# Kernel optimization log

Measured on AMD Instinct MI355X. Metric: run time of the kernel, lower is better.

The kernel has to match this reference:

```python
"""Hybrid post-norm (DeepNorm) decoder block with two parallel token mixers merged by learned sigmoid gates.

One layer: x <- LayerNorm(alpha * x + W_out( sum_i sigmoid(g_i(x)) * P_i(branch_i(x)) )).
  branch A: S5-style complex-diagonal SSM (64 groups x 16 channels, 64-dim complex state per group),
            ZOH discretisation, associative scan over positions, y = Re(C s) + D u, GLU, times SiLU gate.
  branch B: sliding-window (128) grouped-query attention (16 q heads / 4 kv heads, head_dim 64) with
            learned per-head sinks and a shared T5 relative-position bias, in banded 128-query blocks,
            times SiLU gate.
Inputs : x (BATCH, SEQ, D_MODEL) float32 plus parameters (per-layer ones carry a leading DEPTH axis).
Output : (BATCH, SEQ, D_MODEL).
"""
import math
import jax, jax.numpy as jnp
from jax import lax

D_MODEL = 2048
BATCH = 4
SEQ = 8192
DEPTH = 1

D_SSM = 1024
SSM_GROUP = 16
N_SSM_GROUPS = D_SSM // SSM_GROUP
SSM_STATE = 64
DT_MIN = 0.001
DT_MAX = 0.1
N_Q_HEADS = 16
N_KV_HEADS = 4
HEAD_DIM = 64
Q_PER_KV = N_Q_HEADS // N_KV_HEADS
D_ATTN = N_Q_HEADS * HEAD_DIM
D_KV = N_KV_HEADS * HEAD_DIM
WINDOW = 128
BLOCK = 128
N_BUCKETS = 32
MAX_DISTANCE = 128
N_BRANCHES = 2
D_IN = D_SSM + D_SSM + D_ATTN + D_KV + D_KV + D_ATTN + N_BRANCHES * D_MODEL
DEEPNORM_ALPHA = (2.0 * DEPTH) ** 0.25
DEEPNORM_BETA = (8.0 * DEPTH) ** -0.25
LN_EPS = 1e-5
NEG_INF = -1e30


def _split_columns(proj):
    sizes = (D_SSM, D_SSM, D_ATTN, D_KV, D_KV, D_ATTN, N_BRANCHES * D_MODEL)
    points = []
    acc = 0
    for s in sizes[:-1]:
        acc += s
        points.append(acc)
    return jnp.split(proj, points, axis=-1)


def _layer_norm(x, gain, bias):
    xf = x.astype(jnp.float32)
    mu = jnp.mean(xf, axis=-1, keepdims=True)
    var = jnp.mean(jnp.square(xf - mu), axis=-1, keepdims=True)
    y = (xf - mu) * lax.rsqrt(var + LN_EPS) * gain.astype(jnp.float32) + bias.astype(jnp.float32)
    return y.astype(x.dtype)


def _t5_causal_bucket(dist):
    max_exact = N_BUCKETS // 2
    is_small = dist < max_exact
    d = jnp.maximum(dist, 1).astype(jnp.float32)
    large = max_exact + (jnp.log(d / max_exact) / math.log(MAX_DISTANCE / max_exact)
                         * (N_BUCKETS - max_exact)).astype(jnp.int32)
    large = jnp.minimum(large, N_BUCKETS - 1)
    return jnp.where(is_small, dist, large)


def _band_bias_and_mask(rel_bias_table, n_blocks):
    i = jnp.arange(BLOCK)[:, None]
    j = jnp.arange(2 * BLOCK)[None, :]
    dist = BLOCK + i - j
    band_ok = (dist >= 0) & (dist < WINDOW)
    bucket = _t5_causal_bucket(jnp.clip(dist, 0, None))
    bias = rel_bias_table.astype(jnp.float32)[bucket]
    bias = jnp.transpose(bias, (2, 0, 1)).reshape(N_KV_HEADS, Q_PER_KV, BLOCK, 2 * BLOCK)
    n = jnp.arange(n_blocks)[:, None, None]
    key_abs = n * BLOCK - BLOCK + j[None]
    mask = band_ok[None] & (key_abs >= 0)
    return bias, mask[None, :, None, None]


def _sliding_window_gqa(q, k, v, sinks, rel_bias_table):
    b, s, _ = q.shape
    nb = s // BLOCK
    q = q.reshape(b, nb, BLOCK, N_KV_HEADS, Q_PER_KV, HEAD_DIM)

    def band(t):
        t = t.reshape(b, s, N_KV_HEADS, HEAD_DIM)
        t = jnp.pad(t, ((0, 0), (BLOCK, 0), (0, 0), (0, 0))).reshape(b, nb + 1, BLOCK, N_KV_HEADS, HEAD_DIM)
        return jnp.concatenate([t[:, :-1], t[:, 1:]], axis=2)

    kb, vb = band(k), band(v)
    bias, mask = _band_bias_and_mask(rel_bias_table, nb)
    logits = jnp.einsum("bnqkgd,bnskd->bnkgqs", q, kb).astype(jnp.float32) * (HEAD_DIM ** -0.5)
    logits = jnp.where(mask, logits + bias, NEG_INF)
    sink = sinks.astype(jnp.float32).reshape(N_KV_HEADS, Q_PER_KV)[None, None, :, :, None, None]
    m = jnp.maximum(jnp.max(logits, axis=-1, keepdims=True), sink)
    p = jnp.exp(logits - m)
    p = p / (jnp.sum(p, axis=-1, keepdims=True) + jnp.exp(sink - m))
    out = jnp.einsum("bnkgqs,bnskd->bnqkgd", p.astype(vb.dtype), vb)
    return out.reshape(b, s, D_ATTN)


def _s5_scan_op(e1, e2):
    a1, b1 = e1
    a2, b2 = e2
    return a1 * a2, a2 * b1 + b2


def _s5_ssm(u, lam_re, lam_im, b_re, b_im, c_re, c_im, d_skip, log_step):
    b, s, _ = u.shape
    f32 = jnp.float32
    step = jnp.exp(log_step.astype(f32))[:, None]
    lam = lax.complex(lam_re.astype(f32), lam_im.astype(f32))
    lam_bar = jnp.exp(lam * step)
    b_cplx = lax.complex(b_re.astype(f32), b_im.astype(f32))
    b_bar = ((lam_bar - 1.0) / lam)[..., None] * b_cplx
    ug = u.astype(f32).reshape(b, s, N_SSM_GROUPS, SSM_GROUP)
    bu = lax.complex(jnp.einsum("bsgh,gph->sbgp", ug, jnp.real(b_bar)),
                     jnp.einsum("bsgh,gph->sbgp", ug, jnp.imag(b_bar)))
    a = jnp.broadcast_to(lam_bar[None, None], (s, 1, N_SSM_GROUPS, SSM_STATE))
    _, states = lax.associative_scan(_s5_scan_op, (a, bu), axis=0)
    y = (jnp.einsum("sbgp,ghp->bsgh", jnp.real(states), c_re.astype(f32))
         - jnp.einsum("sbgp,ghp->bsgh", jnp.imag(states), c_im.astype(f32)))
    y = y + d_skip.astype(f32).reshape(N_SSM_GROUPS, SSM_GROUP) * ug
    return y.reshape(b, s, D_SSM)


def setup_inputs(seed: int = 0) -> dict:
    key = jax.random.key(seed)
    ks = jax.random.split(key, 20)
    f32 = jnp.float32
    x = jax.random.normal(ks[0], (BATCH, SEQ, D_MODEL), f32)
    w_in = jax.random.normal(ks[1], (DEPTH, D_MODEL, D_IN), f32) * D_MODEL ** -0.5
    n_idx = jnp.arange(SSM_STATE, dtype=f32)
    ssm_lambda_re = -0.5 + 0.01 * jax.random.normal(ks[2], (DEPTH, N_SSM_GROUPS, SSM_STATE), f32)
    ssm_lambda_im = math.pi * n_idx + 0.01 * jax.random.normal(ks[3], (DEPTH, N_SSM_GROUPS, SSM_STATE), f32)
    ssm_b_re = jax.random.normal(ks[4], (DEPTH, N_SSM_GROUPS, SSM_STATE, SSM_GROUP), f32) * (2.0 * SSM_GROUP) ** -0.5
    ssm_b_im = jax.random.normal(ks[5], (DEPTH, N_SSM_GROUPS, SSM_STATE, SSM_GROUP), f32) * (2.0 * SSM_GROUP) ** -0.5
    ssm_c_re = jax.random.normal(ks[6], (DEPTH, N_SSM_GROUPS, SSM_GROUP, SSM_STATE), f32) * SSM_STATE ** -0.5
    ssm_c_im = jax.random.normal(ks[7], (DEPTH, N_SSM_GROUPS, SSM_GROUP, SSM_STATE), f32) * SSM_STATE ** -0.5
    ssm_d = jax.random.normal(ks[8], (DEPTH, D_SSM), f32)
    ssm_log_step = jax.random.uniform(ks[9], (DEPTH, N_SSM_GROUPS), f32,
                                      minval=math.log(DT_MIN), maxval=math.log(DT_MAX))
    w_glu = jax.random.normal(ks[10], (DEPTH, D_SSM, 2 * D_SSM), f32) * D_SSM ** -0.5
    attn_sinks = jax.random.normal(ks[11], (DEPTH, N_Q_HEADS), f32)
    rel_bias_table = 0.5 * jax.random.normal(ks[12], (N_BUCKETS, N_Q_HEADS), f32)
    w_branch_ssm = jax.random.normal(ks[13], (DEPTH, D_SSM, D_MODEL), f32) * D_SSM ** -0.5 * DEEPNORM_BETA
    w_branch_attn = jax.random.normal(ks[14], (DEPTH, D_ATTN, D_MODEL), f32) * D_ATTN ** -0.5 * DEEPNORM_BETA
    w_out = jax.random.normal(ks[15], (DEPTH, D_MODEL, D_MODEL), f32) * D_MODEL ** -0.5 * DEEPNORM_BETA
    ln_gain = 1.0 + 0.02 * jax.random.normal(ks[16], (DEPTH, D_MODEL), f32)
    ln_bias = 0.02 * jax.random.normal(ks[17], (DEPTH, D_MODEL), f32)
    return {"x": x, "w_in": w_in, "ssm_lambda_re": ssm_lambda_re, "ssm_lambda_im": ssm_lambda_im,
            "ssm_b_re": ssm_b_re, "ssm_b_im": ssm_b_im, "ssm_c_re": ssm_c_re, "ssm_c_im": ssm_c_im,
            "ssm_d": ssm_d, "ssm_log_step": ssm_log_step, "w_glu": w_glu, "attn_sinks": attn_sinks,
            "rel_bias_table": rel_bias_table, "w_branch_ssm": w_branch_ssm, "w_branch_attn": w_branch_attn,
            "w_out": w_out, "ln_gain": ln_gain, "ln_bias": ln_bias}


def reference(x, w_in, ssm_lambda_re, ssm_lambda_im, ssm_b_re, ssm_b_im, ssm_c_re, ssm_c_im,
              ssm_d, ssm_log_step, w_glu, attn_sinks, rel_bias_table, w_branch_ssm, w_branch_attn,
              w_out, ln_gain, ln_bias):
    for layer in range(DEPTH):
        proj = jnp.einsum("bsd,de->bse", x, w_in[layer])
        u_ssm, z_ssm, q, k, v, z_attn, gate_logits = _split_columns(proj)

        y_ssm = _s5_ssm(u_ssm, ssm_lambda_re[layer], ssm_lambda_im[layer], ssm_b_re[layer], ssm_b_im[layer],
                        ssm_c_re[layer], ssm_c_im[layer], ssm_d[layer], ssm_log_step[layer])
        glu_in = jax.nn.gelu(y_ssm, approximate=False)
        glu_a, glu_b = jnp.split(jnp.einsum("bsc,ce->bse", glu_in, w_glu[layer].astype(jnp.float32)), 2, axis=-1)
        h_ssm = (glu_a * jax.nn.sigmoid(glu_b)).astype(x.dtype) * jax.nn.silu(z_ssm)

        h_attn = _sliding_window_gqa(q, k, v, attn_sinks[layer], rel_bias_table) * jax.nn.silu(z_attn)

        gates = jax.nn.sigmoid(gate_logits.astype(jnp.float32)).astype(x.dtype)
        gate_ssm, gate_attn = jnp.split(gates, 2, axis=-1)
        merged = (gate_ssm * jnp.einsum("bsc,cd->bsd", h_ssm, w_branch_ssm[layer])
                  + gate_attn * jnp.einsum("bsc,cd->bsd", h_attn, w_branch_attn[layer]))
        out = jnp.einsum("bsd,de->bse", merged, w_out[layer])

        x = _layer_norm(DEEPNORM_ALPHA * x + out.astype(x.dtype), ln_gain[layer], ln_bias[layer])
    return x
```

## Files before the change

### kernel.hip

```cpp
#include <hip/hip_runtime.h>
#include <hip/hip_cooperative_groups.h>
#include <cstdio>
#include <cstdint>
namespace cg = cooperative_groups;

#ifndef MK_N_LAUNCHES
#define MK_N_LAUNCHES 1
#endif

constexpr int BATCH = 4, SEQ = 8192, DM = 2048, M = BATCH * SEQ;
constexpr int D_SSM = 1024, NG = 64, GRP = 16, NST = 64;
constexpr int NQH = 16, NKVH = 4, HD = 64, D_ATTN = 1024, D_KV = 256;
constexpr int D_IN = 8704;
constexpr float LN_EPS = 1e-5f;
constexpr float LOG2E = 1.4426950408889634f;
#define DEEPNORM_ALPHA 1.189207115002721f

namespace pg8 {
#define PG8_LAS __attribute__((address_space(3)))
typedef unsigned short bf16_t;
typedef short bf16x8 __attribute__((ext_vector_type(8)));
typedef float f32x4 __attribute__((ext_vector_type(4)));
typedef unsigned u32x4 __attribute__((ext_vector_type(4)));
constexpr int BM = 256, BK = 64, HALF = 128, HTB = HALF * BK * 2, STAGE_BYTES = 8 * HTB, NXCD = 8, WGM = 8;
// ... 164 lines not shown
        if (wr == 1) PG8_BAR;
        PG8_WAIT_V(2); PG8_BAR;
        PG8_STAGE(PG8_SB(1, 0), cB + kstepB, voffB); PG8_STAGE(PG8_SA(1, 0), cA + kstepA, voffA); PG8_STAGE(PG8_SB(1, 1), cB + hstepB + kstepB, voffB);
        PG8_WAIT_V(6); PG8_BAR;
    } else {
        PG8_STAGE(PG8_SB(0, 0), cB, voffB); PG8_STAGE(PG8_SA(0, 0), cA, voffA); PG8_STAGE(PG8_SB(0, 1), cB + hstepB, voffB); PG8_STAGE(PG8_SA(0, 1), cA + hstepA, voffA);
        if (wr == 1) PG8_BAR;
        PG8_WAIT_V(4); PG8_BAR;
        PG8_STAGE(PG8_SB(1, 0), cB + kstepB, voffB); PG8_STAGE(PG8_SA(1, 0), cA + kstepA, voffA); PG8_STAGE(PG8_SB(1, 1), cB + hstepB + kstepB, voffB);
        PG8_WAIT_V(6); PG8_BAR;
    }
    for (;;) {
        const bool has_next = S.next(ui + 1, nxt);
        const char* nA = has_next ? PG8_TILEA(nxt.pm) : cA; const char* nB = has_next ? (const char*)g.Bt + (size_t)nxt.pn * tstepB : cB;
        for (int t = 0; t < nt; t += 2) {
            const bool last = (t == nt - 2);
            const char* a1 = cA + (size_t)(t + 1) * kstepA;
            const char* a2 = last ? nA : cA + (size_t)(t + 2) * kstepA; const char* b2 = last ? nB : cB + (size_t)(t + 2) * kstepB;
            const char* a3 = a2 + kstepA; const char* b3 = b2 + kstepB;
            if (last && has_next) S.a_ready(nxt);
            if constexpr (SP2) {
            PG8_LDB(B0, 0, 0); PG8_LDB(B1, 0, 1); PG8_SCHED; PG8_LDA(At, 0, 0); PG8_STAGE(PG8_SA(1, 1), a1 + hstepA, voffA);
            PG8_WAIT_V(8); PG8_WAIT_L(0); PG8_BAR; PG8_MMA(0, 0, At, B0); PG8_MMA(0, 1, At, B1); PG8_BAR; PG8_SCHED;
            PG8_LDA(At, 0, 1); PG8_STAGE(PG8_SB(0, 0), b2, voffB); PG8_STAGE(PG8_SB(0, 1), b2 + hstepB, voffB); PG8_STAGE(PG8_SA(0, 0), a2, voffA);
            PG8_WAIT_V(8); PG8_WAIT_L(0); PG8_BAR; PG8_MMA(1, 0, At, B0); PG8_MMA(1, 1, At, B1); PG8_BAR; PG8_SCHED;
            PG8_LDB(B0, 1, 0); PG8_LDB(B1, 1, 1); PG8_SCHED; PG8_LDA(At, 1, 0); PG8_STAGE(PG8_SA(0, 1), a2 + hstepA, voffA);
            PG8_WAIT_V(8); PG8_WAIT_L(0); PG8_BAR; PG8_MMA(0, 0, At, B0); PG8_MMA(0, 1, At, B1); PG8_BAR; PG8_SCHED;
            PG8_LDA(At, 1, 1); PG8_STAGE(PG8_SB(1, 0), b3, voffB); PG8_STAGE(PG8_SB(1, 1), b3 + hstepB, voffB); PG8_STAGE(PG8_SA(1, 0), a3, voffA);
            PG8_WAIT_V(8); PG8_WAIT_L(0); PG8_BAR; PG8_MMA(1, 0, At, B0); PG8_MMA(1, 1, At, B1); PG8_BAR; PG8_SCHED;
            } else {
            PG8_LDB(B0, 0, 0); PG8_SCHED; PG8_LDA(At, 0, 0); PG8_STAGE(PG8_SA(1, 1), a1 + hstepA, voffA);
            PG8_WAIT_L(8); PG8_BAR; PG8_WAIT_L(0); PG8_MMA(0, 0, At, B0); PG8_BAR; PG8_SCHED;
            PG8_LDB(B1, 0, 1); PG8_STAGE(PG8_SB(0, 0), b2, voffB);
            PG8_BAR; PG8_WAIT_L(0); PG8_MMA(0, 1, At, B1); PG8_BAR;
            PG8_LDA(At, 0, 1); PG8_STAGE(PG8_SA(0, 0), a2, voffA);
            PG8_BAR; PG8_WAIT_L(0); PG8_MMA(1, 0, At, B0); PG8_BAR; PG8_SCHED;
            PG8_STAGE(PG8_SB(0, 1), b2 + hstepB, voffB);
            PG8_WAIT_V(6); PG8_BAR; PG8_MMA(1, 1, At, B1); PG8_BAR;
            PG8_LDB(B0, 1, 0); PG8_SCHED; PG8_LDA(At, 1, 0); PG8_STAGE(PG8_SA(0, 1), a2 + hstepA, voffA);
            PG8_WAIT_L(8); PG8_BAR; PG8_WAIT_L(0); PG8_MMA(0, 0, At, B0); PG8_BAR; PG8_SCHED;
            PG8_LDB(B1, 1, 1); PG8_STAGE(PG8_SB(1, 0), b3, voffB);
            PG8_BAR; PG8_WAIT_L(0); PG8_MMA(0, 1, At, B1); PG8_BAR;
            PG8_LDA(At, 1, 1); PG8_STAGE(PG8_SA(1, 0), a3, voffA);
            PG8_BAR; PG8_WAIT_L(0); PG8_MMA(1, 0, At, B0); PG8_BAR; PG8_SCHED;
            PG8_STAGE(PG8_SB(1, 1), b3 + hstepB, voffB);
            PG8_WAIT_V(6); PG8_BAR; PG8_MMA(1, 1, At, B1); PG8_BAR;
            }
        }
        if constexpr (ALIGN_EPI) { if (wr == 0) PG8_BAR; }
        if constexpr (!Epi::AFTER_DRAIN) { E(acc, cur, wr, wc, fr, fq); S.done(cur); }
        if (!has_next) break;
#pragma unroll
        for (int a = 0; a < 2; ++a)
#pragma unroll
            for (int b = 0; b < 2; ++b)
#pragma unroll
                for (int m = 0; m < 4; ++m)
#pragma unroll
                    for (int n = 0; n < 2; ++n) acc[a][b][m][n] = (f32x4){0.f, 0.f, 0.f, 0.f};
        cur = nxt; cA = nA; cB = nB; ++ui;
        if constexpr (ALIGN_EPI) { if (wr == 1) PG8_BAR; }
    }
    PG8_WAIT_V(0);
    if constexpr (!ALIGN_EPI) { if (wr == 0) PG8_BAR; }
    PG8_BAR;
#undef PG8_TILEA
#undef PG8_SA
#undef PG8_SB
#undef PG8_STAGE
#undef PG8_LDA
#undef PG8_LDB
#undef PG8_MMA
#undef PG8_WAIT_V
#undef PG8_WAIT_L
#undef PG8_BAR
#undef PG8_SCHED
}
}

constexpr int NWAVES = 8;
constexpr int N_PHASES = 8;
constexpr size_t MiB = 1u << 20;
constexpr size_t WS_CTL = 0;
constexpr size_t WS_BIAS = 64 * 1024;
constexpr size_t WS_WIN = 1 * MiB;
constexpr size_t WS_WGLU = 36 * MiB;
constexpr size_t WS_WBS = 40 * MiB, WS_WBA = 44 * MiB;
constexpr size_t WS_WOUT = 48 * MiB;
constexpr size_t WS_XB = 64 * MiB;
constexpr size_t WS_U = 192 * MiB;
constexpr size_t WS_ZS = 256 * MiB;
constexpr size_t WS_Q = 320 * MiB;
constexpr size_t WS_K = 384 * MiB, WS_V = 400 * MiB;
constexpr size_t WS_ZA = 416 * MiB;
constexpr size_t WS_GS = 480 * MiB, WS_GA = 608 * MiB;
constexpr size_t WS_Y = 736 * MiB;
constexpr size_t WS_HA = 800 * MiB;
constexpr size_t WS_TTAB = 56 * MiB;
constexpr size_t WS_FTAB = 57 * MiB;
constexpr size_t WS_AL = 61 * MiB;
constexpr size_t WS_GTAB = 864 * MiB;
constexpr size_t WS_END = 868 * MiB;

constexpr int RING_BYTES = 131072, LDS_BYTES = 147456;

#define GAS __attribute__((address_space(1)))
#define LAS __attribute__((address_space(3)))
typedef unsigned short bf16;
typedef unsigned v4u __attribute__((ext_vector_type(4)));
typedef float f32x4 __attribute__((ext_vector_type(4)));
#define LDS_WAIT() asm volatile("s_waitcnt lgkmcnt(0)" ::: "memory")
__device__ __forceinline__ unsigned f2bf(float f) { unsigned u = __builtin_bit_cast(unsigned, f); return (u + 0x7fffu + ((u >> 16) & 1u)) >> 16; }
__device__ __forceinline__ unsigned pk2(float lo, float hi) { return f2bf(lo) | (f2bf(hi) << 16); }
__device__ __forceinline__ float bf2f(unsigned short h) { return __uint_as_float(((unsigned)h) << 16); }

__device__ __forceinline__ void p0_transpose_item(const float* W, int K, int N, bf16* WT, int k0, int n0, int wt_row0, LAS float* scr, int lane) {
#pragma unroll 8
    for (int i = 0; i < 32; ++i) { const int kk = 2 * i + (lane >> 5); scr[kk * 33 + (lane & 31)] = W[(size_t)(k0 + kk) * N + n0 + (lane & 31)]; }
    LDS_WAIT(); asm volatile("" ::: "memory");
    const int c = lane & 7;
#pragma unroll
    for (int j = 0; j < 4; ++j) { const int n = (lane >> 3) + 8 * j; const LAS float* s = scr + (8 * c) * 33 + n;
        v4u o; o.x = pk2(s[0 * 33], s[1 * 33]); o.y = pk2(s[2 * 33], s[3 * 33]); o.z = pk2(s[4 * 33], s[5 * 33]); o.w = pk2(s[6 * 33], s[7 * 33]);
        *(GAS v4u*)(WT + (size_t)(wt_row0 + n) * K + k0 + 8 * c) = o; }
    LDS_WAIT(); asm volatile("" ::: "memory");
}

__device__ __forceinline__ int t5_bucket(int dist) {
    if (dist < 16) return dist;
    const float d = (float)dist;
    int large = 16 + (int)(logf(d / 16.0f) / logf(8.0f) * 16.0f);
    return large < 31 ? large : 31;
}

struct Args { const float* in[18]; float* out; unsigned char* ws; int ph_lo, ph_hi; };

__device__ __forceinline__ void ssm_simple_unit(const Args& a, int unit, int lane) {
    const int b = unit >> 6, g = unit & 63, p = lane;
    const float* lam_re = a.in[2]; const float* lam_im = a.in[3]; const float* b_re = a.in[4]; const float* b_im = a.in[5];
    const float* c_re = a.in[6]; const float* c_im = a.in[7]; const float* dsk = a.in[8]; const float* lstep = a.in[9];
    const float step = expf(lstep[g]);
    const float lr = lam_re[g * 64 + p], li = lam_im[g * 64 + p];
    const float mag = expf(lr * step); float sn, cs; sincosf(li * step, &sn, &cs);
    const float ar = mag * cs, ai = mag * sn;
    const float nr = ar - 1.0f, ni = ai, den = lr * lr + li * li;
    const float fr = (nr * lr + ni * li) / den, fi = (ni * lr - nr * li) / den;
    float bbr[16], bbi[16], cr[16], ci[16], dd[16];
#pragma unroll
    for (int h = 0; h < 16; ++h) { const float br = b_re[(g * 64 + p) * 16 + h], bi = b_im[(g * 64 + p) * 16 + h];
        bbr[h] = fr * br - fi * bi; bbi[h] = fr * bi + fi * br;
        cr[h] = c_re[(g * 16 + h) * 64 + p]; ci[h] = c_im[(g * 16 + h) * 64 + p]; dd[h] = dsk[g * 16 + h]; }
    const bf16* U = (const bf16*)(a.ws + WS_U) + (size_t)(b * 64 + g) * 8192 * 16;
    bf16* Y = (bf16*)(a.ws + WS_Y) + (size_t)(b * 64 + g) * 8192 * 16;
    const int hown = 8 * (lane & 1) + 4 * ((lane >> 1) & 1) + 2 * ((lane >> 2) & 1) + ((lane >> 3) & 1);
    float sr = 0.f, si = 0.f;
    for (int t = 0; t < 8192; ++t) {
        const v4u u0 = *(const v4u*)(U + (size_t)t * 16), u1 = *(const v4u*)(U + (size_t)t * 16 + 8);
        float u[16] = {pg8::bf_lo(u0.x), pg8::bf_hi(u0.x), pg8::bf_lo(u0.y), pg8::bf_hi(u0.y), pg8::bf_lo(u0.z), pg8::bf_hi(u0.z), pg8::bf_lo(u0.w), pg8::bf_hi(u0.w),
                       pg8::bf_lo(u1.x), pg8::bf_hi(u1.x), pg8::bf_lo(u1.y), pg8::bf_hi(u1.y), pg8::bf_lo(u1.z), pg8::bf_hi(u1.z), pg8::bf_lo(u1.w), pg8::bf_hi(u1.w)};
        float bur = 0.f, bui = 0.f;
#pragma unroll
        for (int h = 0; h < 16; ++h) { bur += bbr[h] * u[h]; bui += bbi[h] * u[h]; }
        const float nsr = ar * sr - ai * si + bur, nsi = ar * si + ai * sr + bui; sr = nsr; si = nsi;
        float z[16];
#pragma unroll
        for (int h = 0; h < 16; ++h) z[h] = cr[h] * sr - ci[h] * si;
#pragma unroll
        for (int i = 0; i < 8; ++i) { const bool up = (lane & 1) != 0; const float send = up ? z[i] : z[i + 8], keep = up ? z[i + 8] : z[i]; z[i] = keep + __shfl_xor(send, 1); }
#pragma unroll
        for (int i = 0; i < 4; ++i) { const bool up = (lane & 2) != 0; const float send = up ? z[i] : z[i + 4], keep = up ? z[i + 4] : z[i]; z[i] = keep + __shfl_xor(send, 2); }
#pragma unroll
        for (int i = 0; i < 2; ++i) { const bool up = (lane & 4) != 0; const float send = up ? z[i] : z[i + 2], keep = up ? z[i + 2] : z[i]; z[i] = keep + __shfl_xor(send, 4); }
        { const bool up = (lane & 8) != 0; const float send = up ? z[0] : z[1], keep = up ? z[1] : z[0]; z[0] = keep + __shfl_xor(send, 8); }
        float tot = z[0]; tot += __shfl_xor(tot, 16); tot += __shfl_xor(tot, 32);
        float uo = 0.f, dv = 0.f;
#pragma unroll
        for (int h = 0; h < 16; ++h) { if (h == hown) { uo = u[h]; dv = dd[h]; } }
        const float y = tot + dv * uo;
        if (lane < 16) Y[(size_t)t * 16 + hown] = (bf16)f2bf(pg8::gelu_f(y));
    }
}

__device__ __forceinline__ void attn_simple_item(const Args& a, int item) {
    const int row = item >> 4, h = item & 15, kvh = h >> 2, t = row & 8191;
    const bf16* Q = (const bf16*)(a.ws + WS_Q); const bf16* Kb = (const bf16*)(a.ws + WS_K); const bf16* Vb = (const bf16*)(a.ws + WS_V);
    const bf16* ZA = (const bf16*)(a.ws + WS_ZA); bf16* HA = (bf16*)(a.ws + WS_HA);
    const float* biasd = (const float*)(a.ws + WS_BIAS) + h * 128;
    float q[64], o[64];
#pragma unroll
    for (int c = 0; c < 8; ++c) { const v4u w = *(const v4u*)(Q + (size_t)row * 1024 + h * 64 + c * 8);
        q[c * 8 + 0] = pg8::bf_lo(w.x); q[c * 8 + 1] = pg8::bf_hi(w.x); q[c * 8 + 2] = pg8::bf_lo(w.y); q[c * 8 + 3] = pg8::bf_hi(w.y);
        q[c * 8 + 4] = pg8::bf_lo(w.z); q[c * 8 + 5] = pg8::bf_hi(w.z); q[c * 8 + 6] = pg8::bf_lo(w.w); q[c * 8 + 7] = pg8::bf_hi(w.w); }
#pragma unroll
    for (int d = 0; d < 64; ++d) o[d] = 0.f;
    float mx = a.in[11][h] * LOG2E, l = 1.0f;
    const int nd = t < 127 ? t : 127;
    for (int dist = 0; dist <= nd; ++dist) {
        const size_t kr = (size_t)(row - dist) * 256 + kvh * 64;
        float s = 0.f;
#pragma unroll
        for (int c = 0; c < 8; ++c) { const v4u w = *(const v4u*)(Kb + kr + c * 8);
            s += q[c * 8 + 0] * pg8::bf_lo(w.x) + q[c * 8 + 1] * pg8::bf_hi(w.x) + q[c * 8 + 2] * pg8::bf_lo(w.y) + q[c * 8 + 3] * pg8::bf_hi(w.y)
               + q[c * 8 + 4] * pg8::bf_lo(w.z) + q[c * 8 + 5] * pg8::bf_hi(w.z) + q[c * 8 + 6] * pg8::bf_lo(w.w) + q[c * 8 + 7] * pg8::bf_hi(w.w); }
        s += biasd[dist];
        const float mn = fmaxf(mx, s), sc = exp2f(mx - mn), pr = exp2f(s - mn);
        l = l * sc + pr; mx = mn;
#pragma unroll
        for (int c = 0; c < 8; ++c) { const v4u w = *(const v4u*)(Vb + kr + c * 8);
            o[c * 8 + 0] = o[c * 8 + 0] * sc + pr * pg8::bf_lo(w.x); o[c * 8 + 1] = o[c * 8 + 1] * sc + pr * pg8::bf_hi(w.x);
            o[c * 8 + 2] = o[c * 8 + 2] * sc + pr * pg8::bf_lo(w.y); o[c * 8 + 3] = o[c * 8 + 3] * sc + pr * pg8::bf_hi(w.y);
            o[c * 8 + 4] = o[c * 8 + 4] * sc + pr * pg8::bf_lo(w.z); o[c * 8 + 5] = o[c * 8 + 5] * sc + pr * pg8::bf_hi(w.z);
            o[c * 8 + 6] = o[c * 8 + 6] * sc + pr * pg8::bf_lo(w.w); o[c * 8 + 7] = o[c * 8 + 7] * sc + pr * pg8::bf_hi(w.w); }
    }
    const float rl = 1.0f / l;
#pragma unroll
    for (int c = 0; c < 8; ++c) { const size_t off = (size_t)row * 1024 + h * 64 + c * 8; const v4u z = *(const v4u*)(ZA + off);
        v4u w; w.x = pk2(o[c * 8 + 0] * rl * pg8::bf_lo(z.x), o[c * 8 + 1] * rl * pg8::bf_hi(z.x)); w.y = pk2(o[c * 8 + 2] * rl * pg8::bf_lo(z.y), o[c * 8 + 3] * rl * pg8::bf_hi(z.y));
// ... 145 lines not shown
    for (int idx = tid; idx < 4 * 192; idx += 512) { const int hl = idx / 192, e = idx - hl * 192, dist = e - 32;
        ((LAS float*)(L + BT))[idx] = (dist >= 0 && dist < 128) ? ((const float*)(ws + WS_BIAS))[(kvh * 4 + hl) * 128 + dist] : -1e30f; }
    __syncthreads();
    const int hl = wave >> 1, hq = kvh * 4 + hl, ql = lane & 31, hh = lane >> 5;
    const float sink2 = a.in[11][hq] * LOG2E;
    const LAS float* bt = (const LAS float*)(L + BT) + hl * 192;
    const unsigned vbase = (unsigned)(uintptr_t)(L + VL);
    for (int qi = 0; qi < 2; ++qi) {
        const int qt = 2 * (wave & 1) + qi;
        const size_t qrow = row0 + 32 * qt + ql;
        bf16x8_t qf[4];
#pragma unroll
        for (int ks = 0; ks < 4; ++ks) qf[ks] = *(const bf16x8_t*)(Q + qrow * 1024 + hq * 64 + 16 * ks + 8 * hh);
        f32x16 s[5];
#pragma unroll
        for (int t5 = 0; t5 < 5; ++t5) { const int kt = qt + t5;
            if (nb == 0 && kt < 4) {
#pragma unroll
                for (int i = 0; i < 16; ++i) s[t5][i] = -1e30f;
            } else {
#pragma unroll
                for (int i = 0; i < 16; ++i) { const int keyl = (i & 3) + 8 * (i >> 2) + 4 * hh; s[t5][i] = bt[160 - 32 * t5 + ql - keyl]; }
                const int key = 32 * kt + ql;
#pragma unroll
                for (int ks = 0; ks < 4; ++ks) { const bf16x8_t Kf = *(const LAS bf16x8_t*)(L + KL + key * 128 + (((2 * ks + hh) ^ ((key >> 1) & 7)) << 4));
                    s[t5] = __builtin_amdgcn_mfma_f32_32x32x16_bf16(Kf, qf[ks], s[t5], 0, 0, 0); }
            } }
        float mx = s[0][0];
#pragma unroll
        for (int t5 = 0; t5 < 5; ++t5)
#pragma unroll
            for (int i = 0; i < 16; ++i) mx = fmaxf(mx, s[t5][i]);
        mx = fmaxf(mx, __shfl_xor(mx, 32)); mx = fmaxf(mx, sink2);
        float ls = 0.f;
#pragma unroll
        for (int t5 = 0; t5 < 5; ++t5)
#pragma unroll
            for (int i = 0; i < 16; ++i) { const float p = __builtin_amdgcn_exp2f(s[t5][i] - mx); s[t5][i] = p; ls += p; }
        ls += __shfl_xor(ls, 32); ls += __builtin_amdgcn_exp2f(sink2 - mx);
        f32x16 o[2];
#pragma unroll
        for (int i = 0; i < 16; ++i) { o[0][i] = 0.f; o[1][i] = 0.f; }
        const int gi = lane >> 4, i_ = lane & 15;
#pragma unroll
        for (int t5 = 0; t5 < 5; ++t5)
#pragma unroll
            for (int sst = 0; sst < 2; ++sst) { const int kt = qt + t5;
                pg8::u32x4 pw4; pw4.x = pg8::cvt_pk_bf16(s[t5][8 * sst + 0], s[t5][8 * sst + 1]); pw4.y = pg8::cvt_pk_bf16(s[t5][8 * sst + 2], s[t5][8 * sst + 3]);
                pw4.z = pg8::cvt_pk_bf16(s[t5][8 * sst + 4], s[t5][8 * sst + 5]); pw4.w = pg8::cvt_pk_bf16(s[t5][8 * sst + 6], s[t5][8 * sst + 7]);
                const bf16x8_t Pf = __builtin_bit_cast(bf16x8_t, pw4);
                const int key = 32 * kt + 16 * sst + 4 * hh + (i_ >> 2);
                const unsigned rowa = vbase + key * 128, sw = ((key >> 1) & 1) << 6;
#pragma unroll
                for (int db = 0; db < 2; ++db) { const unsigned cb_ = (unsigned)(64 * db + 32 * (gi & 1) + 8 * (i_ & 3));
                    const v4i16_t lo = vtr16(rowa + (cb_ ^ sw)), hi = vtr16(rowa + 8 * 128 + (cb_ ^ sw));
                    const bf16x8_t Vf = (bf16x8_t){lo[0], lo[1], lo[2], lo[3], hi[0], hi[1], hi[2], hi[3]};
                    o[db] = __builtin_amdgcn_mfma_f32_32x32x16_bf16(Vf, Pf, o[db], 0, 0, 0); } }
        const float rl = 1.0f / ls;
#pragma unroll
        for (int db = 0; db < 2; ++db)
#pragma unroll
            for (int g4 = 0; g4 < 4; ++g4) { const size_t off = qrow * 1024 + hq * 64 + 32 * db + 8 * g4 + 4 * hh; const v2u z = *(const v2u*)(ZA + off);
                v2u w; w.x = pg8::cvt_pk_bf16(o[db][4 * g4 + 0] * rl * pg8::bf_lo(z.x), o[db][4 * g4 + 1] * rl * pg8::bf_hi(z.x));
                w.y = pg8::cvt_pk_bf16(o[db][4 * g4 + 2] * rl * pg8::bf_lo(z.y), o[db][4 * g4 + 3] * rl * pg8::bf_hi(z.y)); *(v2u*)(HA + off) = w; }
    }
    __syncthreads();
}

__device__ __forceinline__ float wave_sum(float v) {
#pragma unroll
    for (int o = 1; o < 64; o <<= 1) v += __shfl_xor(v, o);
    return v;
}

__global__ void __launch_bounds__(NWAVES * 64, 2) fwd_megakernel(Args args) {
    extern __shared__ __attribute__((aligned(16))) unsigned char lds[];
    cg::grid_group grid = cg::this_grid();
    const int tid = threadIdx.x, lane = tid & 63, wave = __builtin_amdgcn_readfirstlane(tid >> 6);
    const int G = gridDim.x, bx = blockIdx.x;
    const int vcu = (G % 8 == 0) ? (bx % 8) * (G / 8) + bx / 8 : bx;
    unsigned char* ws = args.ws;
    const int lo = args.ph_lo, hi = args.ph_hi;
#define IN(k) (lo <= (k) && (k) < hi)
#define SEAM(k) do { if (IN(k) && IN((k) + 1)) grid.sync(); } while (0)
    LAS unsigned char* ldsl = (LAS unsigned char*)lds;
    const int gw = vcu * NWAVES + wave, NGW = G * NWAVES;
    const int gt = vcu * (NWAVES * 64) + tid, NGT = G * NWAVES * 64;

    if (IN(0)) {
        { const float* x = args.in[0]; bf16* xb = (bf16*)(ws + WS_XB);
          for (size_t i = (size_t)gt; i < (size_t)M * DM / 8; i += NGT) { const f32x4 a = *(const f32x4*)(x + i * 8), b = *(const f32x4*)(x + i * 8 + 4);
              v4u o; o.x = pk2(a[0], a[1]); o.y = pk2(a[2], a[3]); o.z = pk2(b[0], b[1]); o.w = pk2(b[2], b[3]); *(v4u*)(xb + i * 8) = o; } }
        { LAS float* scr = (LAS float*)(ldsl + wave * 16384);
          constexpr int I_IN = (DM / 64) * (D_IN / 32), I_GLU = (D_SSM / 64) * (2048 / 32), I_BS = I_GLU, I_BA = I_GLU, I_OUT = (DM / 64) * (DM / 32);
          constexpr int NITEMS = I_IN + I_GLU + I_BS + I_BA + I_OUT;
          for (int it = gw; it < NITEMS; it += NGW) {
              int r = it;
              if (r < I_IN) { const int nblk = D_IN / 32, kb = r / nblk, nb = r % nblk; p0_transpose_item(args.in[1], DM, D_IN, (bf16*)(ws + WS_WIN), 64 * kb, 32 * nb, 32 * nb, scr, lane); continue; } r -= I_IN;
              if (r < I_GLU) { const int nblk = 2048 / 32, kb = r / nblk, nb = r % nblk, n0 = 32 * nb;
                  const int wrow = 256 * ((n0 & 1023) >> 7) + 128 * (n0 >> 10) + (n0 & 127);
                  p0_transpose_item(args.in[10], D_SSM, 2048, (bf16*)(ws + WS_WGLU), 64 * kb, n0, wrow, scr, lane); continue; } r -= I_GLU;
              if (r < I_BS) { const int nblk = 2048 / 32, kb = r / nblk, nb = r % nblk; p0_transpose_item(args.in[13], D_SSM, DM, (bf16*)(ws + WS_WBS), 64 * kb, 32 * nb, 32 * nb, scr, lane); continue; } r -= I_BS;
              if (r < I_BA) { const int nblk = 2048 / 32, kb = r / nblk, nb = r % nblk; p0_transpose_item(args.in[14], D_ATTN, DM, (bf16*)(ws + WS_WBA), 64 * kb, 32 * nb, 32 * nb, scr, lane); continue; } r -= I_BA;
              { const int nblk = DM / 32, kb = r / nblk, nb = r % nblk; p0_transpose_item(args.in[15], DM, DM, (bf16*)(ws + WS_WOUT), 64 * kb, 32 * nb, 32 * nb, scr, lane); }
          } }
        if (gt < 16 * 128) { const int h = gt >> 7, dist = gt & 127; ((float*)(ws + WS_BIAS))[gt] = args.in[12][t5_bucket(dist) * 16 + h] * LOG2E; }
        __syncthreads();
#if !SIMPLE_SSM
        for (int tg = vcu; tg < 256; tg += G) ssm_tables(args, ldsl, tg, tid);
#endif
    }
    SEAM(0);

    if (IN(1)) {
        pg8::Gemm g{(const bf16*)(ws + WS_XB), (const bf16*)(ws + WS_WIN), DM, 0}; pg8::StaticOrder S; S.init(M, D_IN, G, bx);
        pg8::EpiInProj E{(bf16*)(ws + WS_U), (bf16*)(ws + WS_ZS), (bf16*)(ws + WS_Q), (bf16*)(ws + WS_K), (bf16*)(ws + WS_V), (bf16*)(ws + WS_ZA), (bf16*)(ws + WS_GS), (bf16*)(ws + WS_GA)};
        pg8::gemm_phase<pg8::EpiInProj, pg8::StaticOrder, true, true>(ldsl, g, S, E);
    }
    SEAM(1);

    if (IN(2)) {
#if SIMPLE_SSM
        if (wave == 0) { for (int unit = vcu; unit < BATCH * NG; unit += G) ssm_simple_unit(args, unit, lane); }
#else
        for (int unit = vcu; unit < BATCH * NG; unit += G) ssm_unit(args, ldsl, unit, tid, lane, wave);
#endif
#if SIMPLE_ATTN
        { const int at = vcu * 512 + tid, NAT = G * 512; for (int item = at; item < M * NQH; item += NAT) attn_simple_item(args, item); }
#else
        for (int unit = vcu; unit < BATCH * 64 * NKVH; unit += G) attn_unit(args, ldsl, unit, tid, lane, wave);
#endif
        __syncthreads();
    }
    SEAM(2);

    if (IN(3)) {
        pg8::Gemm g{(const bf16*)(ws + WS_Y), (const bf16*)(ws + WS_WGLU), D_SSM, 1}; pg8::StaticOrder S; S.init(M, 2048, G, bx);
        pg8::EpiGlu E{(const bf16*)(ws + WS_ZS), (bf16*)(ws + WS_Q)};
        pg8::gemm_phase<pg8::EpiGlu, pg8::StaticOrder, true, true>(ldsl, g, S, E);
    }
    SEAM(3);

    if (IN(4)) {
        pg8::Gemm g{(const bf16*)(ws + WS_Q), (const bf16*)(ws + WS_WBS), D_SSM, 0}; pg8::StaticOrder S; S.init(M, DM, G, bx);
        pg8::EpiGate<false> E{(const bf16*)(ws + WS_GS), (bf16*)(ws + WS_XB)};
        pg8::gemm_phase<pg8::EpiGate<false>, pg8::StaticOrder, true, true>(ldsl, g, S, E);
    }
    SEAM(4);

    if (IN(5)) {
        pg8::Gemm g{(const bf16*)(ws + WS_HA), (const bf16*)(ws + WS_WBA), D_ATTN, 0}; pg8::StaticOrder S; S.init(M, DM, G, bx);
        pg8::EpiGate<true> E{(const bf16*)(ws + WS_GA), (bf16*)(ws + WS_XB)};
        pg8::gemm_phase<pg8::EpiGate<true>, pg8::StaticOrder, true, true>(ldsl, g, S, E);
    }
    SEAM(5);

    if (IN(6)) {
        pg8::Gemm g{(const bf16*)(ws + WS_XB), (const bf16*)(ws + WS_WOUT), DM, 0}; pg8::StaticOrder S; S.init(M, DM, G, bx);
        pg8::EpiResid E{args.in[0], args.out};
        pg8::gemm_phase<pg8::EpiResid, pg8::StaticOrder, true, true>(ldsl, g, S, E);
    }
    SEAM(6);

    if (IN(7)) {
        const float* gain = args.in[16]; const float* bias = args.in[17];
        for (int m = gw; m < M; m += NGW) {
            GAS f32x4* xr = (GAS f32x4*)(args.out + (size_t)m * DM) + lane;
            f32x4 v[8]; float s = 0.f;
#pragma unroll
            for (int j = 0; j < 8; ++j) { v[j] = xr[64 * j]; s += (v[j].x + v[j].y) + (v[j].z + v[j].w); }
            const float mean = wave_sum(s) * (1.f / DM); float s2 = 0.f;
#pragma unroll
            for (int j = 0; j < 8; ++j) { v[j] = v[j] - mean; s2 += (v[j].x * v[j].x + v[j].y * v[j].y) + (v[j].z * v[j].z + v[j].w * v[j].w); }
            const float rstd = 1.f / sqrtf(wave_sum(s2) * (1.f / DM) + LN_EPS);
#pragma unroll
            for (int j = 0; j < 8; ++j) { const f32x4 gn = *(const f32x4*)(gain + (64 * j + lane) * 4), bs = *(const f32x4*)(bias + (64 * j + lane) * 4); xr[64 * j] = v[j] * rstd * gn + bs; }
        }
    }
#undef IN
#undef SEAM
}

extern "C" void kernel_launch(void* const* d_in, const int* in_sizes, int n_in, void* d_out, int out_size, void* d_ws, size_t ws_size, hipStream_t stream) {
    static int grid = 0;
    if (grid == 0) {
        if (n_in != 18 || in_sizes[0] != M * DM || out_size != M * DM || ws_size < WS_END) { fprintf(stderr, "kernel_launch: unexpected shapes (n_in %d, in0 %d, out %d, ws %zu); nothing launched\n", n_in, n_in > 0 ? in_sizes[0] : -1, out_size, ws_size); grid = -1; return; }
        int dev = 0, cus = 0, per_cu = 0;
        if (hipGetDevice(&dev) != hipSuccess || hipDeviceGetAttribute(&cus, hipDeviceAttributeMultiprocessorCount, dev) != hipSuccess) { grid = -1; return; }
        if (hipFuncSetAttribute((const void*)fwd_megakernel, hipFuncAttributeMaxDynamicSharedMemorySize, LDS_BYTES) != hipSuccess) { fprintf(stderr, "kernel_launch: hipFuncSetAttribute failed\n"); grid = -1; return; }
        if (hipOccupancyMaxActiveBlocksPerMultiprocessor(&per_cu, (const void*)fwd_megakernel, NWAVES * 64, LDS_BYTES) != hipSuccess || per_cu < 1) { fprintf(stderr, "kernel_launch: occupancy query says %d\n", per_cu); per_cu = 1; }
        (void)hipGetLastError();
        grid = cus * 1;
    }
    if (grid < 0) return;
    Args a{};
// ... 12 lines not shown
```

Before: 2.174 ms.

## Replace cooperative grid.sync with hierarchical per-XCD atomic barrier

Replaces grid.sync at phase seams after phase 0 with a two-level barrier: blocks first arrive on a per-XCD counter, then one leader per XCD arrives on a top-level counter and releases its XCD via a generation word. It aims to reduce cross-die atomic contention and grid-sync latency across the megakernel's phases. The barrier words are reset and a single grid.sync is still used after phase 0. It adds spin loops with a timeout escape, which could silently break synchronisation if the cap is hit.

Measured after the change: 2.021 ms. -7.0%, faster.

```diff
diff --git a/kernel.hip b/kernel.hip
--- a/kernel.hip
+++ b/kernel.hip
@@ -270,6 +270,7 @@
 constexpr int N_PHASES = 8;
 constexpr size_t MiB = 1u << 20;
 constexpr size_t WS_CTL = 0;
+constexpr size_t WS_XBAR = 16 * 1024;
 constexpr size_t WS_BIAS = 64 * 1024;
 constexpr size_t WS_WIN = 1 * MiB;
 constexpr size_t WS_WGLU = 36 * MiB;
@@ -321,6 +322,67 @@
     return large < 31 ? large : 31;
 }
 
+#define XB_TMO      128
+#define XB_XCNT(j)  (256  + 64 * (j))
+#define XB_XSUB(j)  (1280 + 64 * (j))
+#define XB_XGEN(j)  (2304 + 64 * (j))
+#define XB_TOP      3328
+#define XB_TOPGEN   3392
+#define XCD_BAR_WORDS 3456
+#define XB_SPIN_CAP (1u << 18)
+__device__ __forceinline__ unsigned xb_ld(unsigned* p)              { return __hip_atomic_load(p, __ATOMIC_RELAXED, __HIP_MEMORY_SCOPE_AGENT); }
+__device__ __forceinline__ unsigned xb_add(unsigned* p, unsigned v) { return __hip_atomic_fetch_add(p, v, __ATOMIC_RELAXED, __HIP_MEMORY_SCOPE_AGENT); }
+__device__ __forceinline__ unsigned xb_xcc_id() { return (unsigned)__builtin_amdgcn_s_getreg((3 << 11) | 20) & 0xFu; }
+#define XB_SPIN(cond, bar) do { unsigned _sp = 0; while (cond) { __builtin_amdgcn_s_sleep(1); \
+    if ((++_sp & 255u) == 0u) { if (xb_ld(&(bar)[XB_TMO])) break; if (_sp > XB_SPIN_CAP) { atomicAdd(&(bar)[XB_TMO], 1u); break; } } } } while (0)
+struct XcdBarrier { unsigned* bar; unsigned x; volatile LAS unsigned* st; };
+__device__ __forceinline__ XcdBarrier xcd_barrier_post(unsigned* bar, volatile LAS unsigned* st) {
+    XcdBarrier b; b.bar = bar; b.x = xb_xcc_id(); b.st = st;
+    if (threadIdx.x == 0) (void)xb_add(&bar[XB_XCNT(b.x)], 1u);
+    return b;
+}
+__device__ __forceinline__ void xcd_barrier_complete(unsigned* bar, unsigned x, unsigned& nloc, unsigned& nx) {
+    const unsigned G = gridDim.x * gridDim.y * gridDim.z;
+    unsigned sum, cnt, mine, sp = 0u;
+    for (;;) {
+        sum = 0u; cnt = 0u; mine = 0u;
+#pragma unroll
+        for (unsigned j = 0; j < 16; ++j) { const unsigned c = xb_ld(&bar[XB_XCNT(j)]); sum += c; cnt += (c > 0u) ? 1u : 0u; mine = (j == x) ? c : mine; }
+        if (sum == G) break;
+        __builtin_amdgcn_s_sleep(1);
+        if ((++sp & 255u) == 0u) { if (xb_ld(&bar[XB_TMO])) break; if (sp > XB_SPIN_CAP) { atomicAdd(&bar[XB_TMO], 1u); break; } }
+    }
+    nloc = mine > 0u ? mine : 1u; nx = cnt > 0u ? cnt : 1u;
+}
+__device__ __forceinline__ void xcd_barrier(const XcdBarrier& b) {
+    asm volatile("s_waitcnt vmcnt(0)" ::: "memory");
+    __syncthreads();
+    if (threadIdx.x == 0) {
+        unsigned* bar = b.bar;
+        __builtin_amdgcn_s_waitcnt(0);
+        unsigned nloc = b.st[0], nx = b.st[1];
+        if (nloc == 0u) { xcd_barrier_complete(bar, b.x, nloc, nx); b.st[0] = nloc; b.st[1] = nx; }
+        const unsigned old = xb_add(&bar[XB_XSUB(b.x)], 1u);
+        const unsigned gen = old / nloc;
+        if (old + 1u == (gen + 1u) * nloc) {
+            __builtin_amdgcn_fence(__ATOMIC_RELEASE, "agent");
+            asm volatile("s_waitcnt vmcnt(0)" ::: "memory");
+            const unsigned og = xb_add(&bar[XB_TOP], 1u);
+            const unsigned tg = og / nx;
+            if (og + 1u == (tg + 1u) * nx) xb_add(&bar[XB_TOPGEN], 1u);
+            else XB_SPIN(xb_ld(&bar[XB_TOPGEN]) == tg, bar);
+            __builtin_amdgcn_fence(__ATOMIC_ACQUIRE, "agent");
+            xb_add(&bar[XB_XGEN(b.x)], 1u);
+            asm volatile("s_waitcnt vmcnt(0)" ::: "memory");
+        } else {
+            XB_SPIN(xb_ld(&bar[XB_XGEN(b.x)]) == gen, bar);
+            __builtin_amdgcn_fence(__ATOMIC_ACQUIRE, "agent");
+            asm volatile("s_waitcnt vmcnt(0)" ::: "memory");
+        }
+    }
+    __syncthreads();
+}
+
 struct Args { const float* in[18]; float* out; unsigned char* ws; int ph_lo, ph_hi; };
 
 __device__ __forceinline__ void ssm_simple_unit(const Args& a, int unit, int lane) {
@@ -632,8 +694,12 @@
     unsigned char* ws = args.ws;
     const int lo = args.ph_lo, hi = args.ph_hi;
 #define IN(k) (lo <= (k) && (k) < hi)
-#define SEAM(k) do { if (IN(k) && IN((k) + 1)) grid.sync(); } while (0)
+#define SEAM(k) do { if (IN(k) && IN((k) + 1)) xcd_barrier(xbar); } while (0)
     LAS unsigned char* ldsl = (LAS unsigned char*)lds;
+    volatile LAS unsigned* xst = (volatile LAS unsigned*)(ldsl + RING_BYTES);
+    if (tid < 2) xst[tid] = 0u;
+    unsigned* xwords = (unsigned*)(ws + WS_XBAR);
+    XcdBarrier xbar; xbar.bar = xwords; xbar.x = 0; xbar.st = xst;
     const int gw = vcu * NWAVES + wave, NGW = G * NWAVES;
     const int gt = vcu * (NWAVES * 64) + tid, NGT = G * NWAVES * 64;
 
@@ -660,7 +726,11 @@
         for (int tg = vcu; tg < 256; tg += G) ssm_tables(args, ldsl, tg, tid);
 #endif
     }
-    SEAM(0);
+    if (IN(0) && IN(1)) {
+        if (bx == 0) { for (int i = tid; i < XCD_BAR_WORDS; i += NWAVES * 64) __hip_atomic_store(xwords + i, 0u, __ATOMIC_RELAXED, __HIP_MEMORY_SCOPE_AGENT); }
+        grid.sync();
+        xbar = xcd_barrier_post(xwords, xst);
+    }
 
     if (IN(1)) {
         pg8::Gemm g{(const bf16*)(ws + WS_XB), (const bf16*)(ws + WS_WIN), DM, 0}; pg8::StaticOrder S; S.init(M, D_IN, G, bx);
```
